# Kernel optimization log

Hardware: AMD Instinct MI355X
Metric: run time of the kernel (lower is better)

## Reference

```python
import math
import jax
import jax.numpy as jnp
from jax import lax

D_MODEL = 1024
BATCH = 8
SEQ = 2048
DEPTH = 4
DEC_BATCH = 128
DEC_SEQ = 4
PAST_LEN = 2048

HEAD_DIM = 64
A_GROUPS = 4
A_WIDTH = A_GROUPS * HEAD_DIM
A_CONV = 3
B_HEADS = 6
B_DK = HEAD_DIM
B_DV = HEAD_DIM
B_WIDTH = B_HEADS * B_DV
B_QKV = 2 * B_HEADS * B_DK + B_WIDTH
B_CONV = 4
GDN_CHUNK = 64
C_PAIRS = ((128, 1), (512, 4), (2048, 16))
C_HPG = 2
C_HEADS = len(C_PAIRS) * C_HPG
C_WIDTH = C_HEADS * HEAD_DIM
ATTN_BLOCK = 128
ROT_DIM = HEAD_DIM // 4
ROPE_THETA = 500000.0
MIX_WIDTH = A_WIDTH + B_WIDTH + C_WIDTH
EPS = 1e-6
NEG = -1e30
IN_SPLITS = (A_WIDTH, A_WIDTH, A_WIDTH, A_WIDTH,
             B_HEADS * B_DK, B_HEADS * B_DK, B_WIDTH, B_WIDTH, B_HEADS, B_HEADS,
             C_WIDTH, C_WIDTH, C_WIDTH, C_WIDTH)
IN_WIDTH = sum(IN_SPLITS)


def rmsnorm(x, w):
    xf = x.astype(jnp.float32)
    y = xf * lax.rsqrt(jnp.mean(xf * xf, axis=-1, keepdims=True) + EPS) * w.astype(jnp.float32)
    return y.astype(x.dtype)


def l2norm(x):
    return x * lax.rsqrt(jnp.sum(x * x, axis=-1, keepdims=True) + 1e-6)


def split_cols(u):
    out, start = [], 0
    for n in IN_SPLITS:
        out.append(u[..., start:start + n])
        start += n
    return out


def partial_rope(x, pos):
    half = ROT_DIM // 2
    inv_freq = ROPE_THETA ** (-jnp.arange(half, dtype=jnp.float32) * (2.0 / ROT_DIM))
    ang = pos.astype(jnp.float32)[:, None] * inv_freq[None, :]
    cos = jnp.cos(ang)[None, :, None, :]
    sin = jnp.sin(ang)[None, :, None, :]
    xf = x.astype(jnp.float32)
    x1, x2, rest = xf[..., :half], xf[..., half:ROT_DIM], xf[..., ROT_DIM:]
    return jnp.concatenate([x1 * cos - x2 * sin, x2 * cos + x1 * sin, rest], axis=-1).astype(x.dtype)


def causal_dwconv(x, buf, w):
    k_w = w.shape[0]
    t = x.shape[1]
    xp = jnp.concatenate([buf.astype(x.dtype), x], axis=1)
    y = xp[:, 0:t] * w[0]
    for j in range(1, k_w):
        y = y + xp[:, j:j + t] * w[j]
    return y, xp[:, -(k_w - 1):]


def gated_delta_rule(q, k, v, g, beta, s0):
    bsz, t, h, dk = k.shape
    dv = v.shape[-1]
    c = min(GDN_CHUNK, t)
    n = -(-t // c)
    pad = n * c - t

    def chunks(a):
        a = jnp.pad(a, [(0, 0), (0, pad)] + [(0, 0)] * (a.ndim - 2))
        a = a.reshape((bsz, n, c) + a.shape[2:])
        return jnp.moveaxis(a, 3, 1)

    qc, kc, vc, gc, bc = chunks(q), chunks(k), chunks(v), chunks(g), chunks(beta)
    gcum = jnp.cumsum(gc, axis=-1)
    tri = jnp.tril(jnp.ones((c, c), bool))
    strict = jnp.tril(jnp.ones((c, c), bool), -1)
    diff = gcum[..., :, None] - gcum[..., None, :]
    decay = jnp.where(tri, jnp.exp(jnp.where(tri, diff, 0.0)), 0.0)
    kb = kc * bc[..., None]
    lmat = jnp.where(strict, jnp.einsum('bhnid,bhnjd->bhnij', kb, kc) * decay, 0.0)
    eye = jnp.eye(c, dtype=jnp.float32)
    tinv = lax.linalg.triangular_solve(lmat + eye, jnp.broadcast_to(eye, lmat.shape),
                                       left_side=True, lower=True)
    u = tinv @ (vc * bc[..., None])
    w = tinv @ (kb * jnp.exp(gcum)[..., None])
    a_intra = jnp.einsum('bhnid,bhnjd->bhnij', qc, kc) * decay

    def step(s, xs):
        q_i, k_i, u_i, w_i, a_i, g_i = xs
        v_new = u_i - w_i @ s
        o = (q_i * jnp.exp(g_i)[..., None]) @ s + a_i @ v_new
        g_last = g_i[..., -1]
        s = s * jnp.exp(g_last)[..., None, None] + jnp.einsum(
            'bhcd,bhce->bhde', k_i * jnp.exp(g_last[..., None] - g_i)[..., None], v_new)
        return s, o

    xs = tuple(jnp.moveaxis(a, 2, 0) for a in (qc, kc, u, w, a_intra, gcum))
    s_fin, o = lax.scan(step, s0.astype(jnp.float32), xs)
    o = o.transpose(1, 0, 3, 2, 4).reshape(bsz, n * c, h, dv)[:, :t]
    return o, s_fin


def dilated_band_attention(q, k, v, dil, taps):
    bsz, t, h, d = q.shape
    ls = t // dil
    nb = -(-ls // ATTN_BLOCK)
    pad = nb * ATTN_BLOCK - ls

    def streams(a):
        a = a.reshape(bsz, ls, dil, h, d).transpose(0, 2, 1, 3, 4)
        a = jnp.pad(a, ((0, 0), (0, 0), (0, pad), (0, 0), (0, 0)))
        return a.reshape(bsz, dil, nb, ATTN_BLOCK, h, d).astype(jnp.float32)

    def with_prev(a):
        prev = jnp.pad(a[:, :, :-1], ((0, 0), (0, 0), (1, 0), (0, 0), (0, 0), (0, 0)))
        return jnp.concatenate([prev, a], axis=3)

    qs = streams(q)
    kk, vv = with_prev(streams(k)), with_prev(streams(v))
    s = jnp.einsum('brnqhd,brnkhd->brnqhk', qs, kk) * (HEAD_DIM ** -0.5)
    qi = jnp.arange(ATTN_BLOCK)[:, None]
    kj = jnp.arange(2 * ATTN_BLOCK)[None, :]
    dist = ATTN_BLOCK + qi - kj
    band = (dist >= 0) & (dist <= taps)
    blk = jnp.arange(nb)[:, None, None]
    valid = band[None] & ((blk > 0) | (kj >= ATTN_BLOCK)[None])
    s = jnp.where(valid[None, None, :, :, None, :], s, NEG)
    m = jnp.max(s, axis=-1, keepdims=True)
    p = jnp.exp(s - m)
    den = jnp.sum(p, axis=-1)
    o = jnp.einsum('brnqhk,brnkhd->brnqhd', p, vv) / den[..., None]
    lse = m[..., 0] + jnp.log(den)
    o = o.reshape(bsz, dil, nb * ATTN_BLOCK, h, d)[:, :, :ls].transpose(0, 2, 1, 3, 4).reshape(bsz, t, h, d)
    lse = lse.reshape(bsz, dil, nb * ATTN_BLOCK, h)[:, :, :ls].transpose(0, 2, 1, 3).reshape(bsz, t, h)
    return o, lse


def dilated_gather_attention(q, k, v, buf, dil, taps):
    bsz, td, h, d = q.shape
    lb = buf.shape[1]
    rel = jnp.arange(td)[:, None] - jnp.arange(taps + 1)[None, :] * dil
    in_new = rel >= 0
    idx_b = lb + rel
    valid = in_new | (idx_b >= 0)
    past = buf[:, jnp.clip(idx_b, 0, lb - 1)]
    ridx = jnp.clip(rel, 0, td - 1)
    sel = in_new[None, :, :, None, None]
    keys = jnp.where(sel, k[:, ridx], past[:, :, :, 0].astype(k.dtype)).astype(jnp.float32)
    vals = jnp.where(sel, v[:, ridx], past[:, :, :, 1].astype(v.dtype)).astype(jnp.float32)
    s = jnp.einsum('bqhd,bqkhd->bqhk', q.astype(jnp.float32), keys) * (HEAD_DIM ** -0.5)
    s = jnp.where(valid[None, :, None, :], s, NEG)
    m = jnp.max(s, axis=-1, keepdims=True)
    p = jnp.exp(s - m)
    den = jnp.sum(p, axis=-1)
    o = jnp.einsum('bqhk,bqkhd->bqhd', p, vals) / den[..., None]
    lse = m[..., 0] + jnp.log(den)
    return o, lse


def mixer_sublayer(hn, pos, buf_a, buf_b, s0, kv_bufs, w_in_l, w_out_l, conv_a_w_l, conv_b_w_l,
                   a_log_l, dt_bias_l, gdn_norm_w_l):
    bsz, t, _ = hn.shape
    u = hn @ w_in_l
    (a_x, a_cg, a_bg, a_z, b_q, b_k, b_v, b_z, b_a, b_b, c_q, c_k, c_v, c_z) = split_cols(u)

    a_conv, buf_a_new = causal_dwconv(a_cg * a_x, buf_a, conv_a_w_l)
    y_a = a_bg * a_conv * jax.nn.silu(a_z)

    qkv, buf_b_new = causal_dwconv(jnp.concatenate([b_q, b_k, b_v], axis=-1), buf_b, conv_b_w_l)
    qkv = jax.nn.silu(qkv).astype(jnp.float32)
    nqk = B_HEADS * B_DK
    gq = l2norm(qkv[..., :nqk].reshape(bsz, t, B_HEADS, B_DK)) * (B_DK ** -0.5)
    gk = l2norm(qkv[..., nqk:2 * nqk].reshape(bsz, t, B_HEADS, B_DK))
    gv = qkv[..., 2 * nqk:].reshape(bsz, t, B_HEADS, B_DV)
    g = -jnp.exp(a_log_l.astype(jnp.float32)) * jax.nn.softplus(
        b_a.astype(jnp.float32) + dt_bias_l.astype(jnp.float32))
    beta = jax.nn.sigmoid(b_b.astype(jnp.float32))
    o_b, s_new = gated_delta_rule(gq, gk, gv, g, beta, s0)
    y_b = rmsnorm(o_b, gdn_norm_w_l).reshape(bsz, t, B_WIDTH).astype(hn.dtype) * jax.nn.silu(b_z)

    cq = partial_rope(c_q.reshape(bsz, t, C_HEADS, HEAD_DIM), pos)
    ck = partial_rope(c_k.reshape(bsz, t, C_HEADS, HEAD_DIM), pos)
    cv = c_v.reshape(bsz, t, C_HEADS, HEAD_DIM)
    outs, lses, kv_new = [], [], []
    for gi, (win, dil) in enumerate(C_PAIRS):
        taps = win // dil
        qg = cq[:, :, gi * C_HPG:(gi + 1) * C_HPG]
        kg = ck[:, :, gi * C_HPG:(gi + 1) * C_HPG]
        vg = cv[:, :, gi * C_HPG:(gi + 1) * C_HPG]
        kv_rows = jnp.stack([kg, vg], axis=2)
        if kv_bufs is None:
            o, lse = dilated_band_attention(qg, kg, vg, dil, taps)
            kv_new.append(kv_rows[:, -min(win, t):])
        else:
            o, lse = dilated_gather_attention(qg, kg, vg, kv_bufs[gi], dil, taps)
            kv_new.append(kv_rows)
        outs.append(o)
        lses.append(lse)
    alpha = jax.nn.softmax(jnp.stack(lses, axis=2), axis=2)
    o_c = (jnp.stack(outs, axis=2) * alpha[..., None]).reshape(bsz, t, C_WIDTH).astype(hn.dtype)
    y_c = o_c * jax.nn.silu(c_z)

    mix = jnp.concatenate([y_a, y_b, y_c], axis=-1)
    return mix @ w_out_l, buf_a_new, buf_b_new, s_new, kv_new


def trunk(x, c, pos, conv_a_state, conv_b_state, gdn_state, kv_caches, w_in, w_out, w_ada, b_ada,
          norm_w, conv_a_w, conv_b_w, a_log, dt_bias, gdn_norm_w, final_norm_w, w_ada_final, b_ada_final):
    bsz = x.shape[0]
    new_a, new_b, new_g = [], [], []
    new_kv = [[] for _ in C_PAIRS]
    for l in range(DEPTH):
        if conv_a_state is None:
            buf_a = jnp.zeros((bsz, A_CONV - 1, A_WIDTH), x.dtype)
            buf_b = jnp.zeros((bsz, B_CONV - 1, B_QKV), x.dtype)
            s0 = jnp.zeros((bsz, B_HEADS, B_DK, B_DV), jnp.float32)
            kv_bufs = None
        else:
            buf_a = conv_a_state[l]
            buf_b = conv_b_state[l]
            s0 = gdn_state[l]
            kv_bufs = tuple(cc[l] for cc in kv_caches)
        shift, scale, gate = jnp.split(c @ w_ada[l] + b_ada[l], 3, axis=-1)
        hn = rmsnorm(x, norm_w[l]) * (1 + scale[:, None]) + shift[:, None]
        out, buf_a, buf_b, s_new, kv_rows = mixer_sublayer(
            hn, pos, buf_a, buf_b, s0, kv_bufs, w_in[l], w_out[l], conv_a_w[l], conv_b_w[l],
            a_log[l], dt_bias[l], gdn_norm_w[l])
        x = x + (1 + gate[:, None]) * out
        new_a.append(buf_a)
        new_b.append(buf_b)
        new_g.append(s_new)
        for gi in range(len(C_PAIRS)):
            new_kv[gi].append(kv_rows[gi])
    shift, scale = jnp.split(c @ w_ada_final + b_ada_final, 2, axis=-1)
    y = rmsnorm(x, final_norm_w) * (1 + scale[:, None]) + shift[:, None]
    return (y, jnp.stack(new_a), jnp.stack(new_b), jnp.stack(new_g),
            [jnp.stack(r) for r in new_kv])
# ... rest of the reference not shown
```

## Files before the change

kernel.hip:

```cpp
#include <hip/hip_runtime.h>
#include <cstdio>
#include <cstdint>
namespace pg8 {
#define PG8_LAS __attribute__((address_space(3)))
typedef unsigned short bf16_t;
typedef short bf16x8 __attribute__((ext_vector_type(8)));
typedef float f32x4 __attribute__((ext_vector_type(4)));
typedef unsigned u32x4 __attribute__((ext_vector_type(4)));
constexpr int BM = 256, BK = 64, HALF = 128, HTB = HALF * BK * 2  , STAGE_BYTES = 8 * HTB, NXCD = 8, WGM = 8;

__host__ __device__ __forceinline__ int lds_byte(int r, int c) { const int st = (r >> 4) * 2 + (c >> 5), rr = r & 15, cc = c & 31, ob = rr * 64 + cc * 2; return st * 1024 + (ob ^ (((ob >> 9) & 1) << 5)); }
__host__ __device__ __forceinline__ void stage_rc(int b, int& R, int& C) { const int st = b / 1024, sb = b % 1024, swz = sb ^ (((sb >> 9) & 1) << 5); R = (st >> 1) * 16 + swz / 64; C = (st & 1) * 32 + (swz % 64) / 2; }
__host__ __device__ __forceinline__ int perm32(int rho) { const int n = rho >> 4, i = rho & 15; return 8 * (i >> 2) + 4 * n + (i & 3); }

struct Unit { int pm, pn; };
struct Gemm { const bf16_t* A; const bf16_t* Bt; int M, N, K; };

struct StaticOrder {
    int nM, nN, nwg, G, c;
    __host__ __device__ void init(int M, int N, int G_, int c_) { nM = M / BM; nN = N / BM; nwg = nM * nN; G = G_; c = c_; }
    __host__ __device__ bool next(int i, Unit& u) const {
        const long L = (long)i * G + c; if (L >= nwg) return false;
        int wgid = (int)L; { const int q = nwg / NXCD, r = nwg % NXCD, xcd = wgid % NXCD, off = wgid / NXCD; wgid = (xcd < r ? xcd * (q + 1) : r * (q + 1) + (xcd - r) * q) + off; }
        const int nig = WGM * nN, gid = wgid / nig, fm = gid * WGM, gsz = (nM - fm) < WGM ? (nM - fm) : WGM;
// ... 282 lines not shown
#define XB_XSUB(j)  (1280 + 64 * (j))
#define XB_XGEN(j)  (2304 + 64 * (j))
#define XB_TOP      3328
#define XB_TOPGEN   3392
#define XCD_BAR_WORDS 3456
#define XB_SPIN_CAP (1u << 18)

__device__ __forceinline__ unsigned xb_ld(unsigned* p)              { return __hip_atomic_load(p, __ATOMIC_RELAXED, __HIP_MEMORY_SCOPE_AGENT); }
__device__ __forceinline__ unsigned xb_add(unsigned* p, unsigned v) { return __hip_atomic_fetch_add(p, v, __ATOMIC_RELAXED, __HIP_MEMORY_SCOPE_AGENT); }
__device__ __forceinline__ unsigned xb_xcc_id() { return (unsigned)__builtin_amdgcn_s_getreg((3 << 11) | 20) & 0xFu; }
#define XB_SPIN(cond, bar) do { unsigned _sp = 0; while (cond) { __builtin_amdgcn_s_sleep(1); \
    if ((++_sp & 255u) == 0u) { if (xb_ld(&(bar)[XB_TMO])) break; if (_sp > XB_SPIN_CAP) { atomicAdd(&(bar)[XB_TMO], 1u); break; } } } } while (0)

struct XcdBarrier {
    unsigned* bar; unsigned x;
    volatile LAS unsigned* st;
};

__device__ __forceinline__ XcdBarrier xcd_barrier_post(unsigned* bar, volatile LAS unsigned* st) {
    XcdBarrier b; b.bar = bar; b.x = xb_xcc_id(); b.st = st;
    if (threadIdx.x == 0) (void)xb_add(&bar[XB_XCNT(b.x)], 1u);
    return b;
}
__device__ __forceinline__ void xcd_barrier_complete(unsigned* bar, unsigned x, unsigned& nloc, unsigned& nx) {
    const unsigned G = gridDim.x * gridDim.y * gridDim.z;
    unsigned sum, cnt, mine, sp = 0u;
    for (;;) {
        sum = 0u; cnt = 0u; mine = 0u;
#pragma unroll
        for (unsigned j = 0; j < 16; ++j) { const unsigned c = xb_ld(&bar[XB_XCNT(j)]); sum += c; cnt += (c > 0u) ? 1u : 0u; mine = (j == x) ? c : mine; }
        if (sum == G) break;
        __builtin_amdgcn_s_sleep(1);
        if ((++sp & 255u) == 0u) { if (xb_ld(&bar[XB_TMO])) break; if (sp > XB_SPIN_CAP) { atomicAdd(&bar[XB_TMO], 1u); break; } }
    }
    nloc = mine > 0u ? mine : 1u; nx = cnt > 0u ? cnt : 1u;
}

__device__ __forceinline__ void xcd_barrier(const XcdBarrier& b) {
    asm volatile("s_waitcnt vmcnt(0)" ::: "memory");
    __syncthreads();
    if (threadIdx.x == 0) {
        unsigned* bar = b.bar;
        __builtin_amdgcn_s_waitcnt(0);
        unsigned nloc = b.st[0], nx = b.st[1];
        if (nloc == 0u) { xcd_barrier_complete(bar, b.x, nloc, nx); b.st[0] = nloc; b.st[1] = nx; }
        const unsigned old = xb_add(&bar[XB_XSUB(b.x)], 1u);
        const unsigned gen = old / nloc;
        if (old + 1u == (gen + 1u) * nloc) {
            __builtin_amdgcn_fence(__ATOMIC_RELEASE, "agent");
            asm volatile("s_waitcnt vmcnt(0)" ::: "memory");
            const unsigned og = xb_add(&bar[XB_TOP], 1u);
            const unsigned tg = og / nx;
            if (og + 1u == (tg + 1u) * nx) xb_add(&bar[XB_TOPGEN], 1u);
            else XB_SPIN(xb_ld(&bar[XB_TOPGEN]) == tg, bar);
            __builtin_amdgcn_fence(__ATOMIC_ACQUIRE, "agent");
            xb_add(&bar[XB_XGEN(b.x)], 1u);
            asm volatile("s_waitcnt vmcnt(0)" ::: "memory");
        } else {
            XB_SPIN(xb_ld(&bar[XB_XGEN(b.x)]) == gen, bar);
            __builtin_amdgcn_fence(__ATOMIC_ACQUIRE, "agent");
            asm volatile("s_waitcnt vmcnt(0)" ::: "memory");
        }
    }
    __syncthreads();
}
#define SYNC() __syncthreads()
#define WAVE_LDS_FENCE() do { asm volatile("s_waitcnt lgkmcnt(0)" ::: "memory"); } while (0)
#define COMPILER_MEM_FENCE() asm volatile("" ::: "memory")
#define FAST_SIN(x) __sinf(x)
#define FAST_COS(x) __cosf(x)
DEVFN f32x4 mfma16(bf16x8 a, bf16x8 b, f32x4 c) { return __builtin_amdgcn_mfma_f32_16x16x32_bf16(a, b, c, 0, 0, 0); }
DEVFN float shfl_xor_f(float v, int m) { return __shfl_xor(v, m); }
DEVFN float shfl_f(float v, int src) { return __shfl(v, src); }
DEVFN float shfl_up_f(float v, int d) { return __shfl_up(v, d); }
DEVFN Ctx relaunder(const Ctx& C0) {
    Ctx C = C0; int tid = C0.tid; asm volatile("" : "+v"(tid)); C.tid = tid; C.lane = tid & 63; C.wave = __builtin_amdgcn_readfirstlane(tid >> 6); return C;
}
DEVFN float FMA_OP(float a, float b, float c) { float r; asm("v_fma_f32 %0, %1, %2, %3" : "=v"(r) : "v"(a), "v"(b), "v"(c)); return r; }
#define QUEUE_PULL(p) __hip_atomic_fetch_add((p), 1u, __ATOMIC_RELAXED, __HIP_MEMORY_SCOPE_AGENT)
#define VM_DRAIN() asm volatile("s_waitcnt vmcnt(0)" ::: "memory")
#define VM_WAIT_N(n) asm volatile("s_waitcnt vmcnt(" #n ")" ::: "memory")
#define RAW_SYNC() do { asm volatile("s_waitcnt lgkmcnt(0)" ::: "memory"); __builtin_amdgcn_s_barrier(); asm volatile("" ::: "memory"); } while (0)
#define DMA16(gptr, ldsbase, lane) __builtin_amdgcn_global_load_lds((const unsigned*)(gptr), (LDSQ unsigned*)(ldsbase), 16, 0, 0)
DEVFN float wave_sum(float v) {
#pragma unroll
    for (int o = 1; o < 64; o <<= 1) v += shfl_xor_f(v, o);
    return v;
}
DEVFN void p0_transpose_item(const float* W, int N, int nsrc0, bf16_t* WT, int ndst0, int k0, LDSQ float* scr, int lane) {
#pragma unroll 8
    for (int i = 0; i < 32; ++i) { const int kk = 2 * i + (lane >> 5); scr[kk * 33 + (lane & 31)] = W[(size_t)(k0 + kk) * N + nsrc0 + (lane & 31)]; }
    WAVE_LDS_FENCE();
    const int c = lane & 7;
#pragma unroll
    for (int j = 0; j < 4; ++j) { const int n = (lane >> 3) + 8 * j; const LDSQ float* s = scr + (8 * c) * 33 + n;
        u32x4 o; o.x = pk2(s[0 * 33], s[1 * 33]); o.y = pk2(s[2 * 33], s[3 * 33]); o.z = pk2(s[4 * 33], s[5 * 33]); o.w = pk2(s[6 * 33], s[7 * 33]);
        *(u32x4*)(WT + (size_t)(ndst0 + n) * 1024 + k0 + 8 * c) = o; }
    WAVE_LDS_FENCE();
}
DEVFN void phase_p0a(const Ctx& C) {
    LDSQ float* scr = (LDSQ float*)(C.lds + C.wave * 16384);
    const int gw = C.cu * 8 + C.wave, NGW = C.ncu * 8;
    bf16_t* WIN = WSP(bf16_t, WS_WIN); bf16_t* WOUT = WSP(bf16_t, WS_WOUT); bf16_t* WADA = WSP(bf16_t, WS_WADA);
    constexpr int I_IN = 4 * 16 * 128, I_OUT = 4 * 16 * 32, I_ADA = 4 * 16 * 96, I_FIN = 16 * 64;
    for (int it = gw; it < I_IN + I_OUT + I_ADA + I_FIN; it += NGW) {
        int r = it;
        if (r < I_IN) { const int l = r / 2048, rr = r % 2048, kb = rr / 128, nb = rr % 128, nd = 32 * nb, ns = nd < 2560 ? nd : nd + 12;
            p0_transpose_item(C.w_in + (size_t)l * 1024 * IN_W, IN_W, ns, WIN + (size_t)l * 4096 * 1024, nd, 64 * kb, scr, C.lane); continue; }
        r -= I_IN;
        if (r < I_OUT) { const int l = r / 512, rr = r % 512, kb = rr / 32, nb = rr % 32;
            p0_transpose_item(C.w_out + (size_t)l * 1024 * 1024, 1024, 32 * nb, WOUT + (size_t)l * 1024 * 1024, 32 * nb, 64 * kb, scr, C.lane); continue; }
        r -= I_OUT;
        if (r < I_ADA) { const int l = r / 1536, rr = r % 1536, kb = rr / 96, nb = rr % 96;
            p0_transpose_item(C.w_ada + (size_t)l * 1024 * 3072, 3072, 32 * nb, WADA + (size_t)l * 3072 * 1024, 32 * nb, 64 * kb, scr, C.lane); continue; }
        r -= I_ADA;
        { const int kb = r / 64, nb = r % 64;
            p0_transpose_item(C.w_ada_final, 2048, 32 * nb, WADA + (size_t)12288 * 1024, 32 * nb, 64 * kb, scr, C.lane); }
    }
    const int gt = C.cu * 512 + C.tid, NGT = C.ncu * 512;
    float* WAB = WSP(float, WS_WAB);
    for (int i = gt; i < 4 * 12 * 1024; i += NGT) { const int l = i / 12288, j = (i / 1024) % 12, k = i % 1024; WAB[i] = C.w_in[((size_t)l * 1024 + k) * IN_W + 2560 + j]; }
    unsigned* CB = WSP(unsigned, WS_CB);
    for (int i = gt; i < 256 * 512; i += NGT) { const int row = i / 512, c = 2 * (i % 512); float a = 0.f, b = 0.f;
        if (row < NBP) { a = C.c_prompt[row * 1024 + c]; b = C.c_prompt[row * 1024 + c + 1]; }
        else if (row < NBROW) { a = C.c_sample[(row - NBP) * 1024 + c]; b = C.c_sample[(row - NBP) * 1024 + c + 1]; }
        CB[i] = pk2(a, b); }
    float* ROPE = WSP(float, WS_ROPE);
    for (int i = gt; i < 2052 * 8; i += NGT) { const int pos = i >> 3, j = i & 7;
        const float invf[8] = {1.0f, 0.1939227432012558f, 0.03760603070259094f, 0.007292664609849453f, 0.0014142135623842478f, 0.00027424818836152554f, 5.3182957344688475e-05f, 1.0313385246263351e-05f};
        float fr = 1.0f;
#pragma unroll
        for (int q = 0; q < 8; ++q) fr = (j == q) ? invf[q] : fr;
        const float ang = (float)pos * fr;
        const double a = (double)ang, tw = 6.283185307179586476925;
        const double kq = __builtin_floor(a / tw + 0.5); const float red = (float)(a - kq * tw);
        ROPE[pos * 16 + j] = FAST_COS(red); ROPE[pos * 16 + 8 + j] = FAST_SIN(red); }
}
DEVFN int brow_of(int m) { return m < M_P ? (m >> 11) : NBP + ((m - M_P) >> 2); }
DEVFN const float* xrow_l0(const Ctx& C, int m) { return m < M_P ? C.x_prompt + (size_t)m * 1024 : C.x_sample + (size_t)(m - M_P) * 1024; }
DEVFN void phase_norm(const Ctx& C, int l) {
    const int gw = C.cu * 8 + C.wave, NGW = C.ncu * 8;
    const float* X = WSP(float, WS_X); bf16_t* HN = WSP(bf16_t, WS_HN); float* AB = WSP(float, WS_AB);
    const float* MOD = WSP(float, WS_MOD); const float* WAB = WSP(float, WS_WAB) + l * 12 * 1024;
    const f32x4* nw = (const f32x4*)(C.norm_w + l * 1024) + C.lane;
    for (int m = gw; m < M_T; m += NGW) {
        const f32x4* xr = (const f32x4*)(l == 0 ? xrow_l0(C, m) : X + (size_t)m * 1024) + C.lane;
        const float* mod = MOD + (size_t)brow_of(m) * NMOD + l * 3072;
        f32x4 v[4]; float s = 0.f;
#pragma unroll
        for (int j = 0; j < 4; ++j) { v[j] = xr[64 * j]; s += (v[j].x * v[j].x + v[j].y * v[j].y) + (v[j].z * v[j].z + v[j].w * v[j].w); }
        const float rstd = RSQF(wave_sum(s) * (1.f / 1024.f) + 1e-6f);
#pragma unroll
        for (int j = 0; j < 4; ++j) { const f32x4 w = nw[64 * j], sh = ((const f32x4*)mod)[64 * j + C.lane], sc = ((const f32x4*)(mod + 1024))[64 * j + C.lane];
            v[j] = v[j] * rstd * w * (sc + 1.0f) + sh; }
        u32x2* o8 = (u32x2*)(HN + (size_t)m * 1024) + C.lane;
#pragma unroll
        for (int j = 0; j < 4; ++j) { u32x2 o; o.x = pk2(v[j].x, v[j].y); o.y = pk2(v[j].z, v[j].w); o8[64 * j] = o; }
        float myab = 0.f;
#pragma unroll
        for (int q = 0; q < 12; ++q) { float d = 0.f;
#pragma unroll
            for (int j = 0; j < 4; ++j) { const f32x4 w = ((const f32x4*)(WAB + q * 1024))[64 * j + C.lane]; d += (v[j].x * w.x + v[j].y * w.y) + (v[j].z * w.z + v[j].w * w.w); }
            d = wave_sum(d); myab = (C.lane == q) ? d : myab; }
        if (C.lane < 12) AB[(size_t)m * 16 + C.lane] = myab;
    }
}
DEVFN void phase_final(const Ctx& C) {
    const int gw = C.cu * 8 + C.wave, NGW = C.ncu * 8;
    const float* X = WSP(float, WS_X); const float* MOD = WSP(float, WS_MOD);
    const f32x4* nw = (const f32x4*)C.final_norm_w + C.lane;
    for (int m = gw; m < M_T; m += NGW) {
        const f32x4* xr = (const f32x4*)(X + (size_t)m * 1024) + C.lane;
        const float* mod = MOD + (size_t)brow_of(m) * NMOD + 12288;
        f32x4 v[4]; float s = 0.f;
#pragma unroll
        for (int j = 0; j < 4; ++j) { v[j] = xr[64 * j]; s += (v[j].x * v[j].x + v[j].y * v[j].y) + (v[j].z * v[j].z + v[j].w * v[j].w); }
        const float rstd = RSQF(wave_sum(s) * (1.f / 1024.f) + 1e-6f);
        f32x4* o = (f32x4*)(C.outp + (m < M_P ? O_YP + (size_t)m * 1024 : O_YS + (size_t)(m - M_P) * 1024)) + C.lane;
#pragma unroll
        for (int j = 0; j < 4; ++j) { const f32x4 w = nw[64 * j], sh = ((const f32x4*)mod)[64 * j + C.lane], sc = ((const f32x4*)(mod + 1024))[64 * j + C.lane];
            o[64 * j] = v[j] * rstd * w * (sc + 1.0f) + sh; }
    }
}
DEVFN bf16x8 lds_frag(const LDSQ bf16_t* base, int ld, int row, int col) { return *(const LDSQ bf16x8*)(base + row * ld + col); }
DEVFN bf16x8 glb_frag(const bf16_t* base, int ld, int row, int col) { return *(const bf16x8*)(base + (size_t)row * ld + col); }
DEVFN bf16x8 zero_frag() { bf16x8 z = {0, 0, 0, 0, 0, 0, 0, 0}; return z; }
DEVFN u32x2 pack4(f32x4 v) { u32x2 o; o.x = pk2(v.x, v.y); o.y = pk2(v.z, v.w); return o; }
constexpr int LDP = 72;
constexpr float NEG_BIG = -1e30f;
DEVFN int inv_perm(int c) { return (c & 32) | (((c >> 2) & 3) << 3) | (((c >> 4) & 1) << 2) | (c & 3); }
DEVFN bf16x8 acc_pair_frag(f32x4 lo, f32x4 hi) { const u32x4 u = {pk2(lo.x, lo.y), pk2(lo.z, lo.w), pk2(hi.x, hi.y), pk2(hi.z, hi.w)}; return __builtin_bit_cast(bf16x8, u); }

DEVFN void conv_a_item(const Ctx& C, int l, int item) {
    const bf16_t* U = WSP(bf16_t, WS_U); bf16_t* MIX = WSP(bf16_t, WS_MIX);
    const int rl = C.tid >> 5, ch = (C.tid & 31) * 8;
    float w[3][8];
#pragma unroll
    for (int j = 0; j < 3; ++j)
#pragma unroll
        for (int e = 0; e < 8; ++e) w[j][e] = C.conv_a_w[(l * 3 + j) * 256 + ch + e];
    for (int pass = 0; pass < 4; ++pass) {
        const int m = item * 64 + pass * 16 + rl;
        const bool smp = m >= M_P; const int b = smp ? (m - M_P) >> 2 : m >> 11, t = smp ? (m - M_P) & 3 : m & 2047;
        float P[3][8];
#pragma unroll
        for (int j = 0; j < 3; ++j) { const int tt = t - 2 + j;
            if (tt >= 0) { const size_t r = (size_t)(m - 2 + j) * NU; float a[8], c[8];
                unpack8(*(const u32x4*)(U + r + UC_AX + ch), a); unpack8(*(const u32x4*)(U + r + UC_ACG + ch), c);
#pragma unroll
                for (int e = 0; e < 8; ++e) P[j][e] = a[e] * c[e]; }
            else if (smp) { const float* s = C.st_conv_a + ((size_t)(l * NBS + b) * 2 + (tt + 2)) * 256 + ch;
#pragma unroll
                for (int e = 0; e < 8; ++e) P[j][e] = s[e]; }
            else {
#pragma unroll
                for (int e = 0; e < 8; ++e) P[j][e] = 0.f; } }
        float bg[8], z[8], y[8];
        unpack8(*(const u32x4*)(U + (size_t)m * NU + UC_ABG + ch), bg); unpack8(*(const u32x4*)(U + (size_t)m * NU + UC_AZ + ch), z);
#pragma unroll
        for (int e = 0; e < 8; ++e) y[e] = bg[e] * (w[0][e] * P[0][e] + w[1][e] * P[1][e] + w[2][e] * P[2][e]) * silu_f(z[e]);
        *(u32x4*)(MIX + (size_t)m * 1024 + ch) = pack8(y);
        const int last = smp ? 4 : 2048;
        if (t >= last - 2) { float* o = C.outp + (smp ? O_CAS + ((size_t)(l * NBS + b) * 2 + (t - 2)) * 256 : O_CAP + ((size_t)(l * NBP + b) * 2 + (t - 2046)) * 256) + ch;
#pragma unroll
            for (int e = 0; e < 8; ++e) o[e] = P[2][e]; }
    }
}

constexpr int GP_KN = 0, GP_QN = 9216, GP_VBT = 18432, GP_KBGT = 27648, GP_KDT = 36864, GP_LB = 46080, GP_TR = 55296, GP_TT = 64512, GP_AM = 73728, GP_WM = 82944,
              GP_LF = 92160  , GP_PT = 109568  , GP_QT = 112128  , GP_G = 114688  ;
DEVFN void gdn_prep_item(const Ctx& C, int l, int item) {
    const int b = item / 192, h = (item / 32) % 6, n = item % 32;
    const int lane = C.lane, quad = lane >> 4, l15 = lane & 15, wave = C.wave;
    const bf16_t* U = WSP(bf16_t, WS_U); const float* AB = WSP(float, WS_AB);
    unsigned char* cbase = C.wsp + WS_GDN + (size_t)item * GDN_CHUNK_BYTES;
    bf16_t* gWm = (bf16_t*)cbase; bf16_t* gQG = (bf16_t*)(cbase + 8192); bf16_t* gAm = (bf16_t*)(cbase + 16384); bf16_t* gKDt = (bf16_t*)(cbase + 24576); bf16_t* gUt = (bf16_t*)(cbase + 32768);
    LDSQ bf16_t* Kn = (LDSQ bf16_t*)(C.lds + GP_KN); LDSQ bf16_t* Qn = (LDSQ bf16_t*)(C.lds + GP_QN); LDSQ bf16_t* VbT = (LDSQ bf16_t*)(C.lds + GP_VBT);
    LDSQ bf16_t* KbgT = (LDSQ bf16_t*)(C.lds + GP_KBGT); LDSQ bf16_t* KDt = (LDSQ bf16_t*)(C.lds + GP_KDT); LDSQ bf16_t* Lb = (LDSQ bf16_t*)(C.lds + GP_LB);
    LDSQ bf16_t* Tr = (LDSQ bf16_t*)(C.lds + GP_TR); LDSQ bf16_t* Tt = (LDSQ bf16_t*)(C.lds + GP_TT); LDSQ bf16_t* Am = (LDSQ bf16_t*)(C.lds + GP_AM); LDSQ bf16_t* Wm = (LDSQ bf16_t*)(C.lds + GP_WM);
    LDSQ float* Lf = (LDSQ float*)(C.lds + GP_LF); LDSQ bf16_t* PT = (LDSQ bf16_t*)(C.lds + GP_PT); LDSQ bf16_t* QT = (LDSQ bf16_t*)(C.lds + GP_QT);
    LDSQ float* gl = (LDSQ float*)(C.lds + GP_G); LDSQ float* gcl = gl + 64; LDSQ float* betal = gl + 128;
    const int i = C.tid >> 3, cg = C.tid & 7, t = 64 * n + i;
    const size_t row = (size_t)b * 2048 + t;
    float q[8], k[8], v[8], xq[8], xk[8], xv[8];
#pragma unroll
    for (int e = 0; e < 8; ++e) { q[e] = 0.f; k[e] = 0.f; v[e] = 0.f; xq[e] = 0.f; xk[e] = 0.f; xv[e] = 0.f; }
    const int cq = h * 64 + 8 * cg;
#pragma unroll
    for (int j = 0; j < 4; ++j) { const int tt = t - 3 + j;
        if (tt >= 0) { const bf16_t* ur = U + (row - 3 + j) * NU + cq;
            unpack8(*(const u32x4*)(ur + UC_BQ), xq); unpack8(*(const u32x4*)(ur + UC_BK), xk); unpack8(*(const u32x4*)(ur + UC_BV), xv);
            const float* wr_ = C.conv_b_w + (size_t)(l * 4 + j) * 1152 + cq;
#pragma unroll
            for (int e = 0; e < 8; ++e) { q[e] += xq[e] * wr_[e]; k[e] += xk[e] * wr_[384 + e]; v[e] += xv[e] * wr_[768 + e]; } } }
    if (n == 31 && i >= 61) { float* o = C.outp + O_CBP + ((size_t)(l * NBP + b) * 3 + (i - 61)) * 1152 + cq;
#pragma unroll
        for (int e = 0; e < 8; ++e) { o[e] = xq[e]; o[384 + e] = xk[e]; o[768 + e] = xv[e]; } }
    float sq = 0.f, sk = 0.f;
#pragma unroll
    for (int e = 0; e < 8; ++e) { q[e] = silu_f(q[e]); k[e] = silu_f(k[e]); v[e] = silu_f(v[e]); sq += q[e] * q[e]; sk += k[e] * k[e]; }
    sq += shfl_xor_f(sq, 1); sq += shfl_xor_f(sq, 2); sq += shfl_xor_f(sq, 4);
    sk += shfl_xor_f(sk, 1); sk += shfl_xor_f(sk, 2); sk += shfl_xor_f(sk, 4);
    const float rq = 0.125f * RSQF(sq + 1e-6f), rk = RSQF(sk + 1e-6f);
#pragma unroll
    for (int e = 0; e < 8; ++e) { q[e] *= rq; k[e] *= rk; }
    if (cg == 0) { const float ga = AB[row * 16 + h], gb = AB[row * 16 + 6 + h];
        gl[i] = -EXPF(C.a_log[l * 6 + h]) * softplus_f(ga + C.dt_bias[l * 6 + h]); betal[i] = sigmoid_f(gb); }
    for (int e = C.tid; e < 2 * 64 * LDP / 2; e += 512) ((LDSQ unsigned*)Tr)[e] = 0u;
    SYNC();
    if (wave == 0) { float x = gl[lane];
// ... 450 lines not shown
            for (int mi = 0; mi < 2; ++mi)
#pragma unroll
                for (int ni = 0; ni < 2; ++ni) acc[mi][ni] = mfma16(bfr[ni], af[mi], acc[mi][ni]); }
        SYNC();
    }
#pragma unroll
    for (int mi = 0; mi < 2; ++mi)
#pragma unroll
        for (int ni = 0; ni < 2; ++ni) E(64 * tm + 32 * wm + 16 * mi + l15, 128 * tn + 32 * wn + 16 * ni + 4 * quad, acc[mi][ni]);
}
constexpr int NWAVES = 8;
constexpr int RING_BYTES = LDS_MISC, MISC_OFF = RING_BYTES + 320, LDS_BYTES = 159744;
constexpr int CW_BAR = 4096;
#ifndef DBL
#define DBL 0
#endif
#define GRID_BAR() xcd_barrier(bar)

__device__ __forceinline__ Ctx fresh_ctx(const Args* ap, LDSQ unsigned char* lds) {
    Ctx C; int tid = threadIdx.x; asm volatile("" : "+v"(tid));
    C.tid = tid; C.lane = tid & 63; C.wave = __builtin_amdgcn_readfirstlane(tid >> 6);
    C.ncu = gridDim.x; { const int bx = blockIdx.x; C.cu = (C.ncu % 8 == 0) ? (bx % 8) * (C.ncu / 8) + bx / 8 : bx; }
    C.lds = lds; C.a = ap; return C;
}
template <int L> __device__ __forceinline__ void layer_body(const Args* ap, LDSQ unsigned char* lds, const XcdBarrier& bar) {
        { const Ctx C = fresh_ctx(ap, lds); phase_norm(C, L); }
#if DBL == 1
        GRID_BAR(); { const Ctx C = fresh_ctx(ap, lds); phase_norm(C, L); }
#endif
        GRID_BAR();
        { const Ctx C = fresh_ctx(ap, lds);
            { const SEpiU SE{WSP(bf16_t, WS_U)};
                for (int u = C.cu; u < 256; u += C.ncu) sgemm_unit(C, WSP(bf16_t, WS_HN) + (size_t)M_P * 1024, WSP(bf16_t, WS_WIN) + (size_t)L * 4096 * 1024, u & 7, u >> 3, SE); }
            pg8::Gemm g{WSP(bf16_t, WS_HN), WSP(bf16_t, WS_WIN) + (size_t)L * 4096 * 1024, M_P, NU, 1024}; pg8::StaticOrder S; S.init(M_P, NU, C.ncu, (int)blockIdx.x);
            pg8::EpiU E{WSP(bf16_t, WS_U), NU};
            pg8::gemm_phase<pg8::EpiU, pg8::StaticOrder, true, true>(C.lds, g, S, E);
#if DBL == 2
            GRID_BAR(); pg8::gemm_phase<pg8::EpiU, pg8::StaticOrder, true, true>(C.lds, g, S, E);
#endif
        }
        GRID_BAR();
        { const Ctx C = fresh_ctx(ap, lds); phase_mid(C, L); }
#if DBL >= 3 && DBL <= 7
        GRID_BAR(); { const Ctx C = fresh_ctx(ap, lds); phase_mid(C, L, true); }
#endif
        GRID_BAR();
        { const Ctx C = fresh_ctx(ap, lds); phase_scan(C, L); }
#if DBL >= 8 && DBL <= 10
        GRID_BAR(); { const Ctx C = fresh_ctx(ap, lds); phase_scan(C, L, true); }
#endif
        GRID_BAR();
        { const Ctx C = fresh_ctx(ap, lds);
            const float* X = WSP(float, WS_X);
            { const SEpiRes SE{L == 0 ? C.x_sample : X + (size_t)M_P * 1024, WSP(float, WS_X), WSP(float, WS_MOD) + L * 3072 + 2048};
                for (int u = C.ncu - 1 - C.cu; u < 64; u += C.ncu) sgemm_unit(C, WSP(bf16_t, WS_MIX) + (size_t)M_P * 1024, WSP(bf16_t, WS_WOUT) + (size_t)L * 1024 * 1024, u & 7, u >> 3, SE); }
            pg8::Gemm g{WSP(bf16_t, WS_MIX), WSP(bf16_t, WS_WOUT) + (size_t)L * 1024 * 1024, M_P, 1024, 1024}; pg8::StaticOrder S; S.init(M_P, 1024, C.ncu, (int)blockIdx.x);
            pg8::EpiRes E{L == 0 ? C.x_prompt : X, L == 0 ? C.x_sample : X + (size_t)M_P * 1024, WSP(float, WS_X), WSP(float, WS_MOD) + L * 3072 + 2048};
#if DBL == 13
            { pg8::EpiRes E2 = E; E2.X = WSP(float, WS_U); pg8::gemm_phase<pg8::EpiRes, pg8::StaticOrder, true, true>(C.lds, g, S, E2); GRID_BAR(); }
#endif
            pg8::gemm_phase<pg8::EpiRes, pg8::StaticOrder, true, true>(C.lds, g, S, E);
        }
        GRID_BAR();
    }

__global__ void __launch_bounds__(NWAVES * 64, 2) mega_fwd(Args args) {
    extern __shared__ __attribute__((aligned(16))) unsigned char lds_raw[];
    Ctx C;
    C.lds = (LDSQ unsigned char*)lds_raw;
    C.tid = threadIdx.x; C.lane = C.tid & 63; C.wave = __builtin_amdgcn_readfirstlane(C.tid >> 6);
    C.ncu = gridDim.x; { const int bx = blockIdx.x; C.cu = (C.ncu % 8 == 0) ? (bx % 8) * (C.ncu / 8) + bx / 8 : bx; }
    C.a = &args;
    volatile LDSQ unsigned* MISC = (volatile LDSQ unsigned*)(C.lds + MISC_OFF);
    for (int u = C.tid; u < (LDS_BYTES - RING_BYTES) / 4; u += NWAVES * 64) ((LDSQ unsigned*)(C.lds + RING_BYTES))[u] = 0u;
    __syncthreads();
    unsigned* ctl = (unsigned*)(C.wsp + WS_CTL);
    XcdBarrier bar = xcd_barrier_post(ctl + CW_BAR, MISC + 8);

    phase_p0a(C);
#if DBL == 11
    GRID_BAR(); phase_p0a(C);
#endif
    GRID_BAR();
    {
        pg8::Gemm g{WSP(bf16_t, WS_CB), WSP(bf16_t, WS_WADA), 256, NMOD, 1024}; pg8::StaticOrder S; S.init(256, NMOD, C.ncu, (int)blockIdx.x);
        pg8::EpiMod E{WSP(float, WS_MOD), C.b_ada, C.b_ada_final};
        pg8::gemm_phase<pg8::EpiMod, pg8::StaticOrder, false, true>(C.lds, g, S, E);
#if DBL == 12
        GRID_BAR(); pg8::gemm_phase<pg8::EpiMod, pg8::StaticOrder, false, true>(C.lds, g, S, E);
#endif
    }
    GRID_BAR();
    layer_body<0>(&args, C.lds, bar); layer_body<1>(&args, C.lds, bar); layer_body<2>(&args, C.lds, bar); layer_body<3>(&args, C.lds, bar);
    { const Ctx C2 = fresh_ctx(&args, C.lds); phase_final(C2); }
#if DBL == 14
    { const Ctx C2 = fresh_ctx(&args, C.lds); phase_final(C2); }
#endif
}

extern "C" void kernel_launch(void* const* d_in, const int* in_sizes, int n_in, void* d_out, int out_size, void* d_ws, size_t ws_size, hipStream_t stream) {
    static int grid = 0;
    if (grid == 0) {
        if (n_in != 23 || out_size != (int)O_END || ws_size < WS_END) { fprintf(stderr, "kernel_launch: unexpected shapes: n_in %d out %d ws %zu\n", n_in, out_size, ws_size); grid = -1; return; }
        int dev = 0, cus = 0, per_cu = 0;
        if (hipGetDevice(&dev) != hipSuccess || hipDeviceGetAttribute(&cus, hipDeviceAttributeMultiprocessorCount, dev) != hipSuccess) { grid = -1; return; }
        if (hipFuncSetAttribute((const void*)mega_fwd, hipFuncAttributeMaxDynamicSharedMemorySize, LDS_BYTES) != hipSuccess) { fprintf(stderr, "kernel_launch: hipFuncSetAttribute failed\n"); grid = -1; return; }
        if (hipOccupancyMaxActiveBlocksPerMultiprocessor(&per_cu, (const void*)mega_fwd, NWAVES * 64, LDS_BYTES) != hipSuccess || per_cu < 1) { fprintf(stderr, "kernel_launch: occupancy query says %d\n", per_cu); }
        (void)hipGetLastError();
        grid = cus;
    }
    if (grid < 0) return;
    if (hipMemsetAsync((char*)d_ws + WS_CTL, 0, CTL_ZERO_BYTES, stream) != hipSuccess) return;
    Args ha{};
    for (int i = 0; i < 23; ++i) ha.in[i] = (const float*)d_in[i];
    ha.out_ = (float*)d_out; ha.ws_ = (unsigned char*)d_ws;
    hipLaunchKernelGGL(mega_fwd, dim3(grid), dim3(NWAVES * 64), LDS_BYTES, stream, ha);
}
```

Measured before the change: 1.961 ms.

## Fuse adaLN modulation GEMM into prep phase and use MFMA for norm projections

```diff
diff --git a/kernel.hip b/kernel.hip
--- a/kernel.hip
+++ b/kernel.hip
@@ -388,14 +388,19 @@
 #define VM_WAIT_N(n) asm volatile("s_waitcnt vmcnt(" #n ")" ::: "memory")
 #define RAW_SYNC() do { asm volatile("s_waitcnt lgkmcnt(0)" ::: "memory"); __builtin_amdgcn_s_barrier(); asm volatile("" ::: "memory"); } while (0)
 #define DMA16(gptr, ldsbase, lane) __builtin_amdgcn_global_load_lds((const unsigned*)(gptr), (LDSQ unsigned*)(ldsbase), 16, 0, 0)
+DEVFN bf16x8 lds_frag_a(const LDSQ bf16_t* base, int ld, int row, int col) { return *(const LDSQ bf16x8*)(base + row * ld + col); }
+DEVFN u32x2 pack4(f32x4 v) { u32x2 o; o.x = pk2(v.x, v.y); o.y = pk2(v.z, v.w); return o; }
 DEVFN float wave_sum(float v) {
 #pragma unroll
     for (int o = 1; o < 64; o <<= 1) v += shfl_xor_f(v, o);
     return v;
 }
 DEVFN void p0_transpose_item(const float* W, int N, int nsrc0, bf16_t* WT, int ndst0, int k0, LDSQ float* scr, int lane) {
-#pragma unroll 8
-    for (int i = 0; i < 32; ++i) { const int kk = 2 * i + (lane >> 5); scr[kk * 33 + (lane & 31)] = W[(size_t)(k0 + kk) * N + nsrc0 + (lane & 31)]; }
+    float tv[32];
+#pragma unroll
+    for (int i = 0; i < 32; ++i) tv[i] = W[(size_t)(k0 + 2 * i + (lane >> 5)) * N + nsrc0 + (lane & 31)];
+#pragma unroll
+    for (int i = 0; i < 32; ++i) scr[(2 * i + (lane >> 5)) * 33 + (lane & 31)] = tv[i];
     WAVE_LDS_FENCE();
     const int c = lane & 7;
 #pragma unroll
@@ -404,33 +409,59 @@
         *(u32x4*)(WT + (size_t)(ndst0 + n) * 1024 + k0 + 8 * c) = o; }
     WAVE_LDS_FENCE();
 }
+constexpr int ADA_LDC = 264;
+DEVFN void adaln_group(const Ctx& C, int grp) {
+    const int lane = C.lane, quad = lane >> 4, l15 = lane & 15, w = C.wave;
+    LDSQ bf16_t* cl = (LDSQ bf16_t*)C.lds;
+    const int n0 = 16 * (4 * grp + (w & 3));
+    const bool fin = n0 >= 12288; const int li = n0 / 3072;
+    const float* W = fin ? C.w_ada_final + (n0 - 12288) : C.w_ada + (size_t)li * 1024 * 3072 + (n0 - li * 3072); const int ldw = fin ? 2048 : 3072;
+    f32x4 acc[9];
+#pragma unroll
+    for (int mt = 0; mt < 9; ++mt) acc[mt] = (f32x4){0.f, 0.f, 0.f, 0.f};
+#pragma unroll 1
+    for (int kq = 0; kq < 4; ++kq) {
+        for (int i = C.tid; i < 144 * 32; i += 512) { const int row = i >> 5, c8 = (i & 31) * 8; float v[8];
+            if (row < NBROW) { const float* src = (row < NBP ? C.c_prompt + (size_t)row * 1024 : C.c_sample + (size_t)(row - NBP) * 1024) + 256 * kq + c8;
+                const f32x4 a = *(const f32x4*)src, bq = *(const f32x4*)(src + 4); v[0] = a.x; v[1] = a.y; v[2] = a.z; v[3] = a.w; v[4] = bq.x; v[5] = bq.y; v[6] = bq.z; v[7] = bq.w; }
+            else {
+#pragma unroll
+                for (int e = 0; e < 8; ++e) v[e] = 0.f; }
+            *(LDSQ u32x4*)(cl + row * ADA_LDC + c8) = pack8(v); }
+        SYNC();
+        if (w < 4) {
+#pragma unroll 2
+            for (int ss = 0; ss < 8; ++ss) { const int k0 = 256 * kq + 32 * ss + 8 * quad; float wv[8];
+#pragma unroll
+                for (int j = 0; j < 8; ++j) wv[j] = W[(size_t)(k0 + j) * ldw + l15];
+                const bf16x8 bfr = __builtin_bit_cast(bf16x8, pack8(wv));
+#pragma unroll
+                for (int mt = 0; mt < 9; ++mt) acc[mt] = mfma16(lds_frag_a(cl, ADA_LDC, 16 * mt + l15, 32 * ss + 8 * quad), bfr, acc[mt]); } }
+        SYNC();
+    }
+    if (w < 4) { const float bias = fin ? C.b_ada_final[n0 - 12288 + l15] : C.b_ada[n0 + l15]; float* MOD = WSP(float, WS_MOD);
+#pragma unroll
+        for (int mt = 0; mt < 9; ++mt)
+#pragma unroll
+            for (int r = 0; r < 4; ++r) { const int row = 16 * mt + 4 * quad + r; if (row < NBROW) MOD[(size_t)row * NMOD + n0 + l15] = acc[mt][r] + bias; } }
+}
 DEVFN void phase_p0a(const Ctx& C) {
+    for (int g = C.cu; g < 224; g += C.ncu) adaln_group(C, g);
     LDSQ float* scr = (LDSQ float*)(C.lds + C.wave * 16384);
     const int gw = C.cu * 8 + C.wave, NGW = C.ncu * 8;
-    bf16_t* WIN = WSP(bf16_t, WS_WIN); bf16_t* WOUT = WSP(bf16_t, WS_WOUT); bf16_t* WADA = WSP(bf16_t, WS_WADA);
-    constexpr int I_IN = 4 * 16 * 128, I_OUT = 4 * 16 * 32, I_ADA = 4 * 16 * 96, I_FIN = 16 * 64;
-    for (int it = gw; it < I_IN + I_OUT + I_ADA + I_FIN; it += NGW) {
+    bf16_t* WIN = WSP(bf16_t, WS_WIN); bf16_t* WOUT = WSP(bf16_t, WS_WOUT);
+    constexpr int I_IN = 4 * 16 * 128, I_OUT = 4 * 16 * 32;
+    for (int it = gw; it < I_IN + I_OUT; it += NGW) {
         int r = it;
         if (r < I_IN) { const int l = r / 2048, rr = r % 2048, kb = rr / 128, nb = rr % 128, nd = 32 * nb, ns = nd < 2560 ? nd : nd + 12;
             p0_transpose_item(C.w_in + (size_t)l * 1024 * IN_W, IN_W, ns, WIN + (size_t)l * 4096 * 1024, nd, 64 * kb, scr, C.lane); continue; }
         r -= I_IN;
-        if (r < I_OUT) { const int l = r / 512, rr = r % 512, kb = rr / 32, nb = rr % 32;
-            p0_transpose_item(C.w_out + (size_t)l * 1024 * 1024, 1024, 32 * nb, WOUT + (size_t)l * 1024 * 1024, 32 * nb, 64 * kb, scr, C.lane); continue; }
-        r -= I_OUT;
-        if (r < I_ADA) { const int l = r / 1536, rr = r % 1536, kb = rr / 96, nb = rr % 96;
-            p0_transpose_item(C.w_ada + (size_t)l * 1024 * 3072, 3072, 32 * nb, WADA + (size_t)l * 3072 * 1024, 32 * nb, 64 * kb, scr, C.lane); continue; }
-        r -= I_ADA;
-        { const int kb = r / 64, nb = r % 64;
-            p0_transpose_item(C.w_ada_final, 2048, 32 * nb, WADA + (size_t)12288 * 1024, 32 * nb, 64 * kb, scr, C.lane); }
+        { const int l = r / 512, rr = r % 512, kb = rr / 32, nb = rr % 32;
+            p0_transpose_item(C.w_out + (size_t)l * 1024 * 1024, 1024, 32 * nb, WOUT + (size_t)l * 1024 * 1024, 32 * nb, 64 * kb, scr, C.lane); }
     }
     const int gt = C.cu * 512 + C.tid, NGT = C.ncu * 512;
-    float* WAB = WSP(float, WS_WAB);
-    for (int i = gt; i < 4 * 12 * 1024; i += NGT) { const int l = i / 12288, j = (i / 1024) % 12, k = i % 1024; WAB[i] = C.w_in[((size_t)l * 1024 + k) * IN_W + 2560 + j]; }
-    unsigned* CB = WSP(unsigned, WS_CB);
-    for (int i = gt; i < 256 * 512; i += NGT) { const int row = i / 512, c = 2 * (i % 512); float a = 0.f, b = 0.f;
-        if (row < NBP) { a = C.c_prompt[row * 1024 + c]; b = C.c_prompt[row * 1024 + c + 1]; }
-        else if (row < NBROW) { a = C.c_sample[(row - NBP) * 1024 + c]; b = C.c_sample[(row - NBP) * 1024 + c + 1]; }
-        CB[i] = pk2(a, b); }
+    bf16_t* WABT = WSP(bf16_t, WS_WAB);
+    for (int i = gt; i < 4 * 16 * 1024; i += NGT) { const int l = i >> 14, j = (i >> 10) & 15, k = i & 1023; WABT[i] = (bf16_t)f2bf(j < 12 ? C.w_in[((size_t)l * 1024 + k) * IN_W + 2560 + j] : 0.f); }
     float* ROPE = WSP(float, WS_ROPE);
     for (int i = gt; i < 2052 * 8; i += NGT) { const int pos = i >> 3, j = i & 7;
         const float invf[8] = {1.0f, 0.1939227432012558f, 0.03760603070259094f, 0.007292664609849453f, 0.0014142135623842478f, 0.00027424818836152554f, 5.3182957344688475e-05f, 1.0313385246263351e-05f};
@@ -444,54 +475,70 @@
 }
 DEVFN int brow_of(int m) { return m < M_P ? (m >> 11) : NBP + ((m - M_P) >> 2); }
 DEVFN const float* xrow_l0(const Ctx& C, int m) { return m < M_P ? C.x_prompt + (size_t)m * 1024 : C.x_sample + (size_t)(m - M_P) * 1024; }
+constexpr int NRM_LD = 1032;
 DEVFN void phase_norm(const Ctx& C, int l) {
-    const int gw = C.cu * 8 + C.wave, NGW = C.ncu * 8;
+    const int gw = C.cu * 8 + C.wave, NGW = C.ncu * 8, lane = C.lane, quad = lane >> 4, l15 = lane & 15;
     const float* X = WSP(float, WS_X); bf16_t* HN = WSP(bf16_t, WS_HN); float* AB = WSP(float, WS_AB);
-    const float* MOD = WSP(float, WS_MOD); const float* WAB = WSP(float, WS_WAB) + l * 12 * 1024;
-    const f32x4* nw = (const f32x4*)(C.norm_w + l * 1024) + C.lane;
-    for (int m = gw; m < M_T; m += NGW) {
-        const f32x4* xr = (const f32x4*)(l == 0 ? xrow_l0(C, m) : X + (size_t)m * 1024) + C.lane;
-        const float* mod = MOD + (size_t)brow_of(m) * NMOD + l * 3072;
-        f32x4 v[4]; float s = 0.f;
-#pragma unroll
-        for (int j = 0; j < 4; ++j) { v[j] = xr[64 * j]; s += (v[j].x * v[j].x + v[j].y * v[j].y) + (v[j].z * v[j].z + v[j].w * v[j].w); }
-        const float rstd = RSQF(wave_sum(s) * (1.f / 1024.f) + 1e-6f);
-#pragma unroll
-        for (int j = 0; j < 4; ++j) { const f32x4 w = nw[64 * j], sh = ((const f32x4*)mod)[64 * j + C.lane], sc = ((const f32x4*)(mod + 1024))[64 * j + C.lane];
-            v[j] = v[j] * rstd * w * (sc + 1.0f) + sh; }
-        u32x2* o8 = (u32x2*)(HN + (size_t)m * 1024) + C.lane;
-#pragma unroll
-        for (int j = 0; j < 4; ++j) { u32x2 o; o.x = pk2(v[j].x, v[j].y); o.y = pk2(v[j].z, v[j].w); o8[64 * j] = o; }
-        float myab = 0.f;
-#pragma unroll
-        for (int q = 0; q < 12; ++q) { float d = 0.f;
-#pragma unroll
-            for (int j = 0; j < 4; ++j) { const f32x4 w = ((const f32x4*)(WAB + q * 1024))[64 * j + C.lane]; d += (v[j].x * w.x + v[j].y * w.y) + (v[j].z * w.z + v[j].w * w.w); }
-            d = wave_sum(d); myab = (C.lane == q) ? d : myab; }
-        if (C.lane < 12) AB[(size_t)m * 16 + C.lane] = myab;
+    const float* MOD = WSP(float, WS_MOD); const bf16_t* WABT = WSP(bf16_t, WS_WAB) + l * 16 * 1024;
+    const f32x4* nw = (const f32x4*)(C.norm_w + l * 1024) + lane;
+    LDSQ bf16_t* hl = (LDSQ bf16_t*)(C.lds + C.wave * (8 * NRM_LD * 2));
+    for (int grp = gw; grp < M_T / 8; grp += NGW) {
+        const int m0 = grp * 8;
+        f32x4 gv[4], sv[4]; int cur = -1;
+#pragma unroll 2
+        for (int r = 0; r < 8; ++r) { const int m = m0 + r;
+            const f32x4* xr = (const f32x4*)(l == 0 ? xrow_l0(C, m) : X + (size_t)m * 1024) + lane;
+            f32x4 v[4]; float s = 0.f;
+#pragma unroll
+            for (int j = 0; j < 4; ++j) { v[j] = xr[64 * j]; s += (v[j].x * v[j].x + v[j].y * v[j].y) + (v[j].z * v[j].z + v[j].w * v[j].w); }
+            const int br = brow_of(m);
+            if (br != cur) { cur = br; const float* mod = MOD + (size_t)br * NMOD + l * 3072;
+#pragma unroll
+                for (int j = 0; j < 4; ++j) { sv[j] = ((const f32x4*)mod)[64 * j + lane]; gv[j] = nw[64 * j] * (((const f32x4*)(mod + 1024))[64 * j + lane] + 1.0f); } }
+            const float rstd = RSQF(wave_sum(s) * (1.f / 1024.f) + 1e-6f);
+            u32x2* o8 = (u32x2*)(HN + (size_t)m * 1024) + lane;
+#pragma unroll
+            for (int j = 0; j < 4; ++j) { const f32x4 y = v[j] * rstd * gv[j] + sv[j]; const u32x2 o = pack4(y); o8[64 * j] = o; *(LDSQ u32x2*)(hl + r * NRM_LD + 256 * j + 4 * lane) = o; } }
+        WAVE_LDS_FENCE();
+        f32x4 a0 = {0.f, 0.f, 0.f, 0.f}, a1 = a0, a2 = a0, a3 = a0;
+#pragma unroll
+        for (int s = 0; s < 32; s += 4) {
+            a0 = mfma16(lds_frag_a(hl, NRM_LD, l15 & 7, 32 * s + 8 * quad), *(const bf16x8*)(WABT + l15 * 1024 + 32 * s + 8 * quad), a0);
+            a1 = mfma16(lds_frag_a(hl, NRM_LD, l15 & 7, 32 * (s + 1) + 8 * quad), *(const bf16x8*)(WABT + l15 * 1024 + 32 * (s + 1) + 8 * quad), a1);
+            a2 = mfma16(lds_frag_a(hl, NRM_LD, l15 & 7, 32 * (s + 2) + 8 * quad), *(const bf16x8*)(WABT + l15 * 1024 + 32 * (s + 2) + 8 * quad), a2);
+            a3 = mfma16(lds_frag_a(hl, NRM_LD, l15 & 7, 32 * (s + 3) + 8 * quad), *(const bf16x8*)(WABT + l15 * 1024 + 32 * (s + 3) + 8 * quad), a3); }
+        const f32x4 acc = (a0 + a1) + (a2 + a3);
+        if (quad < 2 && l15 < 12) {
+#pragma unroll
+            for (int r = 0; r < 4; ++r) AB[(size_t)(m0 + 4 * quad + r) * 16 + l15] = acc[r]; }
+        WAVE_LDS_FENCE();
     }
 }
 DEVFN void phase_final(const Ctx& C) {
     const int gw = C.cu * 8 + C.wave, NGW = C.ncu * 8;
     const float* X = WSP(float, WS_X); const float* MOD = WSP(float, WS_MOD);
     const f32x4* nw = (const f32x4*)C.final_norm_w + C.lane;
-    for (int m = gw; m < M_T; m += NGW) {
-        const f32x4* xr = (const f32x4*)(X + (size_t)m * 1024) + C.lane;
-        const float* mod = MOD + (size_t)brow_of(m) * NMOD + 12288;
-        f32x4 v[4]; float s = 0.f;
-#pragma unroll
-        for (int j = 0; j < 4; ++j) { v[j] = xr[64 * j]; s += (v[j].x * v[j].x + v[j].y * v[j].y) + (v[j].z * v[j].z + v[j].w * v[j].w); }
-        const float rstd = RSQF(wave_sum(s) * (1.f / 1024.f) + 1e-6f);
-        f32x4* o = (f32x4*)(C.outp + (m < M_P ? O_YP + (size_t)m * 1024 : O_YS + (size_t)(m - M_P) * 1024)) + C.lane;
-#pragma unroll
-        for (int j = 0; j < 4; ++j) { const f32x4 w = nw[64 * j], sh = ((const f32x4*)mod)[64 * j + C.lane], sc = ((const f32x4*)(mod + 1024))[64 * j + C.lane];
-            o[64 * j] = v[j] * rstd * w * (sc + 1.0f) + sh; }
+    for (int grp = gw; grp < M_T / 8; grp += NGW) {
+        f32x4 gv[4], sv[4]; int cur = -1;
+#pragma unroll 2
+        for (int r = 0; r < 8; ++r) { const int m = grp * 8 + r;
+            const f32x4* xr = (const f32x4*)(X + (size_t)m * 1024) + C.lane;
+            f32x4 v[4]; float s = 0.f;
+#pragma unroll
+            for (int j = 0; j < 4; ++j) { v[j] = xr[64 * j]; s += (v[j].x * v[j].x + v[j].y * v[j].y) + (v[j].z * v[j].z + v[j].w * v[j].w); }
+            const int br = brow_of(m);
+            if (br != cur) { cur = br; const float* mod = MOD + (size_t)br * NMOD + 12288;
+#pragma unroll
+                for (int j = 0; j < 4; ++j) { sv[j] = ((const f32x4*)mod)[64 * j + C.lane]; gv[j] = nw[64 * j] * (((const f32x4*)(mod + 1024))[64 * j + C.lane] + 1.0f); } }
+            const float rstd = RSQF(wave_sum(s) * (1.f / 1024.f) + 1e-6f);
+            f32x4* o = (f32x4*)(C.outp + (m < M_P ? O_YP + (size_t)m * 1024 : O_YS + (size_t)(m - M_P) * 1024)) + C.lane;
+#pragma unroll
+            for (int j = 0; j < 4; ++j) o[64 * j] = v[j] * rstd * gv[j] + sv[j]; }
     }
 }
 DEVFN bf16x8 lds_frag(const LDSQ bf16_t* base, int ld, int row, int col) { return *(const LDSQ bf16x8*)(base + row * ld + col); }
 DEVFN bf16x8 glb_frag(const bf16_t* base, int ld, int row, int col) { return *(const bf16x8*)(base + (size_t)row * ld + col); }
 DEVFN bf16x8 zero_frag() { bf16x8 z = {0, 0, 0, 0, 0, 0, 0, 0}; return z; }
-DEVFN u32x2 pack4(f32x4 v) { u32x2 o; o.x = pk2(v.x, v.y); o.y = pk2(v.z, v.w); return o; }
 constexpr int LDP = 72;
 constexpr float NEG_BIG = -1e30f;
 DEVFN int inv_perm(int c) { return (c & 32) | (((c >> 2) & 3) << 3) | (((c >> 4) & 1) << 2) | (c & 3); }
@@ -1108,15 +1155,6 @@
     GRID_BAR(); phase_p0a(C);
 #endif
     GRID_BAR();
-    {
-        pg8::Gemm g{WSP(bf16_t, WS_CB), WSP(bf16_t, WS_WADA), 256, NMOD, 1024}; pg8::StaticOrder S; S.init(256, NMOD, C.ncu, (int)blockIdx.x);
-        pg8::EpiMod E{WSP(float, WS_MOD), C.b_ada, C.b_ada_final};
-        pg8::gemm_phase<pg8::EpiMod, pg8::StaticOrder, false, true>(C.lds, g, S, E);
-#if DBL == 12
-        GRID_BAR(); pg8::gemm_phase<pg8::EpiMod, pg8::StaticOrder, false, true>(C.lds, g, S, E);
-#endif
-    }
-    GRID_BAR();
     layer_body<0>(&args, C.lds, bar); layer_body<1>(&args, C.lds, bar); layer_body<2>(&args, C.lds, bar); layer_body<3>(&args, C.lds, bar);
     { const Ctx C2 = fresh_ctx(&args, C.lds); phase_final(C2); }
 #if DBL == 14
```

After: 1.886 ms. -3.8%, faster.
